# Kernel optimization log

Measured on AMD Instinct MI355X. Metric: run time of the kernel, lower is better.

Reference implementation:

```python
import math
import jax, jax.numpy as jnp
from jax import lax
import numpy as np

D_MODEL = 1024
BATCH = 4
SEQ = 8192
DEPTH = 2
DEC_BATCH = 8
DEC_SEQ = 32
PAST_LEN = 2048

CHUNK = 64
N_MEM = 256
Q_BLOCK = 128
EPS = 1e-6
N_EVEN = (DEPTH + 1) // 2
N_ODD = DEPTH // 2
H_A = 4
DK_A = 128
DV_A = 128
W_A = H_A * DV_A
H_B = 4
DK_B = 64
DV_B = 2 * DK_B
W_B = H_B * DV_B
H_X = 4
DH_X = 128
W_X = H_X * DH_X
W_C = D_MODEL
CONV_W = 31
ALIBI_SLOPES = tuple(2.0 ** (-8.0 * (h + 1) / H_B) for h in range(H_B))
SPLIT_EVEN = (H_A * DK_A, H_A * DK_A, W_A, W_A, W_A, H_A, H_A, 2 * H_B * DK_B, 2 * H_B * DK_B, W_B, W_B, W_X, W_X)
N_IN_EVEN = sum(SPLIT_EVEN)
SPLIT_ODD = (W_C, W_C, W_C, W_X, W_X)
N_IN_ODD = sum(SPLIT_ODD)


def lambda_init(layer):
    return 0.8 - 0.6 * math.exp(-0.3 * layer)


def rmsnorm(x, g):
    xf = x.astype(jnp.float32)
    y = xf * lax.rsqrt(jnp.mean(xf * xf, axis=-1, keepdims=True) + EPS)
    return (y * g.astype(jnp.float32)).astype(x.dtype)


def layernorm(x, g, b):
    xf = x.astype(jnp.float32)
    mu = jnp.mean(xf, axis=-1, keepdims=True)
    var = jnp.mean(jnp.square(xf - mu), axis=-1, keepdims=True)
    y = (xf - mu) * lax.rsqrt(var + EPS) * g.astype(jnp.float32) + b.astype(jnp.float32)
    return y.astype(x.dtype)


def split_cols(y, sizes):
    idx = [int(i) for i in np.cumsum(sizes)[:-1]]
    return jnp.split(y, idx, axis=-1)


def mlstm_chunk(state, inp):
    C0, n0, m0 = state
    q, k, v, ig, lf = inp
    L = q.shape[1]
    b = jnp.cumsum(lf, axis=1).transpose(0, 2, 1)
    it = ig.transpose(0, 2, 1)
    causal = jnp.tril(jnp.ones((L, L), dtype=bool))
    logw = jnp.where(causal, b[..., :, None] - b[..., None, :] + it[..., None, :], -jnp.inf)
    g = b + m0[..., None]
    m = jnp.maximum(g, jnp.max(logw, axis=-1))
    w_intra = jnp.exp(logw - m[..., None])
    w_inter = jnp.exp(g - m)
    s = jnp.einsum('blhd,bshd->bhls', q, k) * w_intra
    num = w_inter[..., None] * jnp.einsum('blhd,bhde->bhle', q, C0) + jnp.einsum('bhls,bshe->bhle', s, v)
    den = w_inter * jnp.einsum('blhd,bhd->bhl', q, n0) + jnp.sum(s, axis=-1)
    h = num / jnp.maximum(jnp.abs(den), jnp.exp(-m))[..., None]
    m_last = m[..., -1]
    decay = jnp.exp(g[..., -1] - m_last)
    w_end = jnp.exp(b[..., -1:] - b + it - m_last[..., None])
    C1 = decay[..., None, None] * C0 + jnp.einsum('bhs,bshd,bshe->bhde', w_end, k, v)
    n1 = decay[..., None] * n0 + jnp.einsum('bhs,bshd->bhd', w_end, k)
    return (C1, n1, m_last), h.transpose(0, 2, 1, 3)


def diff_attn_core(q, k, v, qpos, kpos, lam):
    s = jnp.einsum('bqhcd,bkhcd->bhcqk', q, k).astype(jnp.float32) * (DK_B ** -0.5)
    slopes = jnp.array(ALIBI_SLOPES, dtype=jnp.float32)
    dist = jnp.abs(qpos[:, None] - kpos[None, :]).astype(jnp.float32)
    s = s - slopes[:, None, None, None] * dist
    visible = (kpos // CHUNK)[None, :] <= (qpos // CHUNK)[:, None]
    s = jnp.where(visible, s, -jnp.inf)
    p = jax.nn.softmax(s, axis=-1)
    w = p[:, :, 0] - lam * p[:, :, 1]
    return jnp.einsum('bhqk,bkhd->bqhd', w.astype(v.dtype), v)


def diff_attn_prompt(q, k, v, lam):
    bsz, S = q.shape[0], q.shape[1]
    nb = S // Q_BLOCK
    qb = q.reshape(bsz, nb, Q_BLOCK, H_B, 2, DK_B).swapaxes(0, 1)
    kpos = jnp.arange(S)

    def block(args):
        qblk, j = args
        qpos = j * Q_BLOCK + jnp.arange(Q_BLOCK)
        return diff_attn_core(qblk, k, v, qpos, kpos, lam)

    o = lax.map(block, (qb, jnp.arange(nb)))
    return o.swapaxes(0, 1).reshape(bsz, S, H_B, DV_B)


def memory_kv(mem, g, w_kv, kg):
    bsz, M = mem.shape[0], mem.shape[1]
    kv = rmsnorm(mem, g) @ w_kv
    k, v = jnp.split(kv, 2, axis=-1)
    k = rmsnorm(k.reshape(bsz, M, H_X, DH_X), kg)
    return k, v.reshape(bsz, M, H_X, DH_X)


def cross_attn(q, mem_k, mem_v):
    bsz, L = q.shape[0], q.shape[1]
    s = jnp.einsum('blhd,bmhd->bhlm', q, mem_k.astype(q.dtype)).astype(jnp.float32) * (DH_X ** -0.5)
    p = jax.nn.softmax(s, axis=-1).astype(mem_v.dtype)
    return jnp.einsum('bhlm,bmhd->blhd', p, mem_v).reshape(bsz, L, W_X)


def even_layer(x, mem_k, mem_v, hist, norm_g, w_in, b_ig, b_fg, mlstm_g, qn_g, kn_g,
               lq1, lk1, lq2, lk2, subln_g, w_out, xq_g, lam_init):
    f32 = jnp.float32
    bsz, L = x.shape[0], x.shape[1]
    y = rmsnorm(x, norm_g) @ w_in
    aq, ak, av, ao, az, ai, af, bq, bk, bv, bz, xq, xz = split_cols(y, SPLIT_EVEN)
    qa = aq.reshape(bsz, L, H_A, DK_A).astype(f32)
    ka = ak.reshape(bsz, L, H_A, DK_A).astype(f32) * (DK_A ** -0.5)
    va = av.reshape(bsz, L, H_A, DV_A).astype(f32)
    ig = ai.astype(f32) + b_ig.astype(f32)
    lf = jax.nn.log_sigmoid(af.astype(f32) + b_fg.astype(f32))
    qb = rmsnorm(bq.reshape(bsz, L, H_B, 2, DK_B), qn_g)
    kb = rmsnorm(bk.reshape(bsz, L, H_B, 2, DK_B), kn_g)
    vb = bv.reshape(bsz, L, H_B, DV_B)
    lam = (jnp.exp(jnp.sum(lq1.astype(f32) * lk1.astype(f32)))
           - jnp.exp(jnp.sum(lq2.astype(f32) * lk2.astype(f32))) + lam_init)
    if hist is None:
        state0 = (jnp.zeros((bsz, H_A, DK_A, DV_A), f32), jnp.zeros((bsz, H_A, DK_A), f32),
                  jnp.zeros((bsz, H_A), f32))
        n_chunks = L // CHUNK

        def to_chunks(a):
            return a.reshape(bsz, n_chunks, CHUNK, *a.shape[2:]).swapaxes(0, 1)

        state1, ha = lax.scan(mlstm_chunk, state0, tuple(to_chunks(a) for a in (qa, ka, va, ig, lf)))
        ha = ha.swapaxes(0, 1).reshape(bsz, L, H_A, DV_A)
        ob = diff_attn_prompt(qb, kb, vb, lam)
    else:
        k_past, v_past, C0, n0, m0 = hist
        state1, ha = mlstm_chunk((C0.astype(f32), n0.astype(f32), m0.astype(f32)), (qa, ka, va, ig, lf))
        P = k_past.shape[1]
        k_all = jnp.concatenate([k_past.reshape(bsz, P, H_B, 2, DK_B).astype(kb.dtype), kb], axis=1)
        v_all = jnp.concatenate([v_past.astype(vb.dtype), vb], axis=1)
        ob = diff_attn_core(qb, k_all, v_all, P + jnp.arange(L), jnp.arange(P + L), lam)
    oa = rmsnorm(ha, mlstm_g) * jax.nn.sigmoid(ao.astype(f32)).reshape(bsz, L, H_A, DV_A)
    ob = rmsnorm(ob, subln_g) * (1.0 - lam_init)
    ox = cross_attn(rmsnorm(xq.reshape(bsz, L, H_X, DH_X), xq_g), mem_k, mem_v)
    mixed = jnp.concatenate([
        oa.reshape(bsz, L, W_A).astype(x.dtype) * jax.nn.silu(az),
        ob.reshape(bsz, L, W_B) * jax.nn.silu(bz),
        ox.astype(x.dtype) * jax.nn.silu(xz)], axis=-1)
    C1, n1, m1 = state1
    return x + mixed @ w_out, kb.reshape(bsz, L, H_B, 2 * DK_B), vb, C1, n1, m1


def odd_layer(x, mem_k, mem_v, conv_hist, norm_g, w_in, conv_w, conv_b, ln_g, ln_b, w_out, xq_g):
    bsz, L = x.shape[0], x.shape[1]
    y = rmsnorm(x, norm_g) @ w_in
    cu, cg, cz, xq, xz = split_cols(y, SPLIT_ODD)
    u = cu * jax.nn.sigmoid(cg)
    if conv_hist is None:
        u_pad = jnp.pad(u, ((0, 0), (CONV_W - 1, 0), (0, 0)))
    else:
        u_pad = jnp.concatenate([conv_hist.astype(u.dtype), u], axis=1)
    c = lax.conv_general_dilated(u_pad, conv_w.astype(u.dtype)[:, None, :], (1,), 'VALID',
                                 dimension_numbers=('NWC', 'WIO', 'NWC'),
                                 feature_group_count=W_C) + conv_b
    c = jax.nn.silu(layernorm(c, ln_g, ln_b))
    ox = cross_attn(rmsnorm(xq.reshape(bsz, L, H_X, DH_X), xq_g), mem_k, mem_v)
    mixed = jnp.concatenate([c * jax.nn.silu(cz), ox.astype(x.dtype) * jax.nn.silu(xz)], axis=-1)
    return x + mixed @ w_out, u_pad[:, -(CONV_W - 1):]


def setup_inputs(seed: int = 0) -> dict:
    key = jax.random.key(seed)
    keys = iter(jax.random.split(key, 48))

    def nrm(shape, scale):
        return jax.random.normal(next(keys), shape, jnp.float32) * scale

    def gain(shape):
        return 1.0 + nrm(shape, 0.02)

    d_in_a = W_A + W_B + W_X
    d_in_c = W_C + W_X
    return {
        'x_prompt': nrm((BATCH, SEQ, D_MODEL), 1.0),
        'x_sample': nrm((DEC_BATCH, DEC_SEQ, D_MODEL), 1.0),
        'mem_prompt': nrm((BATCH, N_MEM, D_MODEL), 1.0),
        'cache_xk': nrm((DEPTH, DEC_BATCH, N_MEM, H_X, DH_X), 1.0),
        'cache_xv': nrm((DEPTH, DEC_BATCH, N_MEM, H_X, DH_X), 1.0),
        'cache_k': nrm((N_EVEN, DEC_BATCH, PAST_LEN, H_B, 2 * DK_B), 1.0),
        'cache_v': nrm((N_EVEN, DEC_BATCH, PAST_LEN, H_B, DV_B), 1.0),
        'state_C': nrm((N_EVEN, DEC_BATCH, H_A, DK_A, DV_A), 0.5),
        'state_n': nrm((N_EVEN, DEC_BATCH, H_A, DK_A), 0.3),
        'state_m': nrm((N_EVEN, DEC_BATCH, H_A), 0.5),
        'state_conv': nrm((N_ODD, DEC_BATCH, CONV_W - 1, W_C), 0.5),
        'norm_g': gain((DEPTH, D_MODEL)),
        'w_in_a': nrm((N_EVEN, D_MODEL, N_IN_EVEN), D_MODEL ** -0.5),
        'b_ig': nrm((N_EVEN, H_A), 0.1),
        'b_fg': jnp.linspace(3.0, 6.0, H_A, dtype=jnp.float32)[None, :] + nrm((N_EVEN, H_A), 0.1),
        'mlstm_norm_g': gain((N_EVEN, H_A, DV_A)),
        'qn_g': gain((N_EVEN, DK_B)),
        'kn_g': gain((N_EVEN, DK_B)),
        'lam_q1': nrm((N_EVEN, DK_B), 0.1),
        'lam_k1': nrm((N_EVEN, DK_B), 0.1),
        'lam_q2': nrm((N_EVEN, DK_B), 0.1),
        'lam_k2': nrm((N_EVEN, DK_B), 0.1),
        'subln_g': gain((N_EVEN, DV_B)),
        'w_out_a': nrm((N_EVEN, d_in_a, D_MODEL), d_in_a ** -0.5),
        'w_in_c': nrm((N_ODD, D_MODEL, N_IN_ODD), D_MODEL ** -0.5),
        'conv_w': nrm((N_ODD, CONV_W, W_C), CONV_W ** -0.5),
        'conv_b': nrm((N_ODD, W_C), 0.02),
        'conv_ln_g': gain((N_ODD, W_C)),
# ... rest of the reference not shown
```

## Files before the change

kernel.hip:

```cpp
#include <hip/hip_runtime.h>
#include <hip/hip_cooperative_groups.h>
#include <stdint.h>
#include <stdio.h>
namespace cg = cooperative_groups;

typedef unsigned short u16;
using bf16x8 = __attribute__((ext_vector_type(8))) short;
using f32x4  = __attribute__((ext_vector_type(4))) float;
using f32x16 = __attribute__((ext_vector_type(16))) float;
using u32x4  = __attribute__((ext_vector_type(4))) unsigned;
using u32x2  = __attribute__((ext_vector_type(2))) unsigned;
#define LAS __attribute__((address_space(3)))
#define DEVI __device__ __forceinline__

constexpr int NTOKP = 32768, NTOKS = 256, NTOK = 33024;
constexpr int SEQ = 8192, LSAMP = 32, PAST = 2048, SKP = 2112;
constexpr size_t SEG = (size_t)NTOK * 512;
constexpr int NPAD_A = 5760;
constexpr float EPS = 1e-6f;
constexpr float LOG2E = 1.4426950408889634f;
constexpr size_t O_YP = 0, O_PXK = 33816576, O_PXV = 34865152, O_PK = 35913728, O_PV = 52690944,
  O_PC = 69468160, O_PN = 69730304, O_PM = 69732352, O_PCONV = 69732368, O_SK = 69855248, O_SV = 69986320,
  O_SC = 70117392, O_SN = 70641680, O_SM = 70645776, O_SCONV = 70645808;

// ... 348 lines not shown
      } else {
#pragma unroll
        for (int j = 0; j < 8; ++j) v[j] = v[j] * rs * g[j];
        if (!samp) { st_f8(p.out + O_PK + grow * 512 + hd * 128 + c0, v); st_bf8(p.Kb + grow * 512 + hd * 128 + c0, v); }
        else {
          const int sr = (int)grow - NTOKP, bs = sr >> 5, t = sr & 31;
          st_f8(p.out + O_SK + (size_t)sr * 512 + hd * 128 + c0, v);
          st_bf8(p.Ks + ((size_t)(bs * SKP + PAST + t)) * 512 + hd * 128 + c0, v);
        }
      }
    }
    else if (n < 32) {
      if (!samp) st_f8(p.out + O_PV + grow * 512 + hd * 128 + c0, v);
      else st_f8(p.out + O_SV + (size_t)((int)grow - NTOKP) * 512 + hd * 128 + c0, v);
    }
    else if (n < 36) {
#pragma unroll
      for (int j = 0; j < 8; ++j) v[j] = siluf_(v[j]);
      st_bf8(p.Gb + grow * 512 + hd * 128 + c0, v);
    }
    else if (n < 40) {
      float ss = 0.f;
#pragma unroll
      for (int j = 0; j < 8; ++j) ss += v[j] * v[j];
      ss += __shfl_xor(ss, 1); ss += __shfl_xor(ss, 2); ss += __shfl_xor(ss, 4); ss += __shfl_xor(ss, 8);
      const float rs = rsqrtf(ss * (1.f / 128.f) + EPS);
      const float* g = gn;
#pragma unroll
      for (int j = 0; j < 8; ++j) v[j] = v[j] * rs * g[j] * (0.08838834764831845f * LOG2E);
      st_bf8(p.Qx + grow * 512 + hd * 128 + c0, v);
    }
    else if (n < 44) {
#pragma unroll
      for (int j = 0; j < 8; ++j) v[j] = siluf_(v[j]);
      st_bf8(p.Gx + grow * 512 + hd * 128 + c0, v);
    }
    else {
      if (cgp == 0) {
        float g[8];
#pragma unroll
        for (int j = 0; j < 4; ++j) { g[j] = v[j] + gn[j]; g[4 + j] = logsigmoidf_(v[4 + j] + gn[4 + j]); }
        st_f8(p.gates + grow * 8, g);
      }
    }
  }
}

DEVI void epi_mem(const Params& p, LAS char* lds, int l, int brow, int n) {
  const LAS float* Cs = (const LAS float*)lds;
  const int tid = threadIdx.x, cgp = tid & 15, c0 = cgp * 8;
  const int hd = n & 3;
  if (n >= 4) {
    const int b = brow >> 8, m0 = brow & 255;
    store_transposed(lds, p.XVT + ((size_t)((l * 12 + b) * 4 + hd) * 128) * 256 + m0, 256, 1.f);
  }
  float gk[8];
#pragma unroll
  for (int j = 0; j < 8; ++j) gk[j] = p.in[33][l * 128 + c0 + j];
#pragma unroll 1
  for (int it = 0; it < 8; ++it) {
    const int r = it * 16 + (tid >> 4);
    const size_t grow = (size_t)brow + r;
    float v[8];
#pragma unroll
    for (int j = 0; j < 8; ++j) v[j] = Cs[r * 132 + c0 + j];
    if (n < 4) {
      float ss = 0.f;
#pragma unroll
      for (int j = 0; j < 8; ++j) ss += v[j] * v[j];
      ss += __shfl_xor(ss, 1); ss += __shfl_xor(ss, 2); ss += __shfl_xor(ss, 4); ss += __shfl_xor(ss, 8);
      const float rs = rsqrtf(ss * (1.f / 128.f) + EPS);
      const float* g = gk;
#pragma unroll
      for (int j = 0; j < 8; ++j) v[j] = v[j] * rs * g[j];
      st_f8(p.out + O_PXK + ((size_t)l * 1024 + grow) * 512 + hd * 128 + c0, v);
      const int b = (int)grow >> 8, m = (int)grow & 255;
      st_bf8(p.XK + ((size_t)((l * 12 + b) * 256 + m)) * 512 + hd * 128 + c0, v);
    } else {
      st_f8(p.out + O_PXV + ((size_t)l * 1024 + grow) * 512 + hd * 128 + c0, v);
    }
  }
}

DEVI void epi_out(const Params& p, LAS char* lds, int layer, int brow, int n) {
  const LAS float* Cs = (const LAS float*)lds;
  const int tid = threadIdx.x, cgp = tid & 15, c0 = cgp * 8;
#pragma unroll 1
  for (int hb = 0; hb < 2; ++hb) {
    float4 ra[4], rb[4];
#pragma unroll
    for (int q = 0; q < 4; ++q) {
      const size_t grow = (size_t)brow + (hb * 4 + q) * 16 + (tid >> 4);
      const float* res;
      if (layer == 0) res = (grow < NTOKP ? p.in[0] + grow * 1024 : p.in[1] + (grow - NTOKP) * 1024) + n * 128 + c0;
      else res = p.out + grow * 1024 + n * 128 + c0;
      ra[q] = reinterpret_cast<const float4*>(res)[0]; rb[q] = reinterpret_cast<const float4*>(res)[1];
    }
#pragma unroll
    for (int q = 0; q < 4; ++q) {
      const int r = (hb * 4 + q) * 16 + (tid >> 4);
      const size_t grow = (size_t)brow + r;
      float v[8];
#pragma unroll
      for (int j = 0; j < 8; ++j) v[j] = Cs[r * 132 + c0 + j];
      v[0] += ra[q].x; v[1] += ra[q].y; v[2] += ra[q].z; v[3] += ra[q].w; v[4] += rb[q].x; v[5] += rb[q].y; v[6] += rb[q].z; v[7] += rb[q].w;
      st_f8(p.out + grow * 1024 + n * 128 + c0, v);
      if (layer == 0) {
        st_bf8(p.xb + grow * 1024 + n * 128 + c0, v);
        float ss = 0.f;
#pragma unroll
        for (int j = 0; j < 8; ++j) ss += v[j] * v[j];
        ss += __shfl_xor(ss, 1); ss += __shfl_xor(ss, 2); ss += __shfl_xor(ss, 4); ss += __shfl_xor(ss, 8);
        if (cgp == 0) atomicAdd(p.ssq1 + grow, ss);
      }
    }
  }
}

DEVI void epi_in_c(const Params& p, LAS char* lds, int brow, int n) {
  const LAS float* Cs = (const LAS float*)lds;
  const int tid = threadIdx.x, cgp = tid & 15, c0 = cgp * 8;
  u16* U = p.Qa;
  u16* Gc = p.KaT;
  float gx[8];
#pragma unroll
  for (int j = 0; j < 8; ++j) gx[j] = p.in[32][128 + c0 + j];
#pragma unroll 1
  for (int it = 0; it < 8; ++it) {
    const int r = it * 16 + (tid >> 4);
    const size_t grow = (size_t)brow + r;
    float v[8];
#pragma unroll
    for (int j = 0; j < 8; ++j) v[j] = Cs[r * 132 + c0 + j];
    if (n < 16) {
      if (cgp < 8) {
        float u[8];
#pragma unroll
        for (int j = 0; j < 8; ++j) u[j] = v[j] * sigmoidf_(Cs[r * 132 + 64 + c0 + j]);
        st_bf8(U + grow * 1024 + n * 64 + c0, u);
        if (grow < NTOKP) { const int t = (int)grow & 8191, b = (int)grow >> 13; if (t >= SEQ - 30) st_f8(p.out + O_PCONV + ((size_t)(b * 30 + t - (SEQ - 30))) * 1024 + n * 64 + c0, u); }
        else { const int sr = (int)grow - NTOKP, t = sr & 31, b = sr >> 5; if (t >= 2) st_f8(p.out + O_SCONV + ((size_t)(b * 30 + t - 2)) * 1024 + n * 64 + c0, u); }
      }
    } else if (n < 24) {
#pragma unroll
      for (int j = 0; j < 8; ++j) v[j] = siluf_(v[j]);
      st_bf8(Gc + grow * 1024 + (n - 16) * 128 + c0, v);
    } else if (n < 28) {
      float ss = 0.f;
#pragma unroll
      for (int j = 0; j < 8; ++j) ss += v[j] * v[j];
      ss += __shfl_xor(ss, 1); ss += __shfl_xor(ss, 2); ss += __shfl_xor(ss, 4); ss += __shfl_xor(ss, 8);
      const float rs = rsqrtf(ss * (1.f / 128.f) + EPS);
      const float* g = gx;
#pragma unroll
      for (int j = 0; j < 8; ++j) v[j] = v[j] * rs * g[j] * (0.08838834764831845f * LOG2E);
      st_bf8(p.Qx + grow * 512 + (n - 24) * 128 + c0, v);
    } else {
#pragma unroll
      for (int j = 0; j < 8; ++j) v[j] = siluf_(v[j]);
      st_bf8(p.Gx + grow * 512 + (n - 28) * 128 + c0, v);
    }
  }
}

DEVI void gemm_core(LAS char* lds, const u16* A0, const u16* A1, const u16* A2, int lda0, int lda1, int lda2, int segK,
                    const u16* Bt, int K, int brow, int bcol, f32x16 (&acc)[4][2]) {
  const int tid = threadIdx.x, lane = tid & 63, w = tid >> 6, wr = w >> 1, wc = w & 1, r = lane & 31, h = lane >> 5;
#pragma unroll
  for (int i = 0; i < 4; ++i)
#pragma unroll
    for (int j = 0; j < 2; ++j)
#pragma unroll
      for (int e = 0; e < 16; ++e) acc[i][j][e] = 0.f;
  const int nkt = K / 64;
  auto stage = [=](int kt, int buf) __attribute__((always_inline)) {
    const int k0 = kt * 64;
    const int seg = k0 / segK;
    const u16* Ab = (seg == 0 ? A0 : (seg == 1 ? A1 : A2)) + (k0 - seg * segK);
    const int lda = (seg == 0 ? lda0 : (seg == 1 ? lda1 : lda2));
    LAS char* sa = lds + buf * 49152;
    LAS char* sb = sa + 32768;
#pragma unroll
    for (int i = 0; i < 8; ++i) {
      const int pch = i * 256 + tid, row = pch >> 3, lg = (pch & 7) ^ ((row >> 1) & 7);
      glds16(Ab + (size_t)(brow + row) * lda + lg * 8, sa + pch * 16);
    }
#pragma unroll
    for (int i = 0; i < 4; ++i) {
      const int pch = i * 256 + tid, row = pch >> 3, lg = (pch & 7) ^ ((row >> 1) & 7);
      glds16(Bt + (size_t)(bcol + row) * K + k0 + lg * 8, sb + pch * 16);
    }
  };
  lds_barrier();
  stage(0, 0);
  stage(1, 1);
  int buf = 0;
  for (int kt = 0; kt < nkt; ++kt) {
    if (kt + 1 < nkt) asm volatile("s_waitcnt vmcnt(12)" ::: "memory"); else asm volatile("s_waitcnt vmcnt(0)" ::: "memory");
    asm volatile("s_waitcnt lgkmcnt(0)" ::: "memory");
    __builtin_amdgcn_s_barrier();
    if (kt + 2 < nkt) { int nb = buf + 2; if (nb >= 3) nb -= 3; stage(kt + 2, nb); }
    const LAS char* sa = lds + buf * 49152;
    const LAS char* sb = sa + 32768;
    bf16x8 af[2][4], bfr[2][2];
#pragma unroll
    for (int i = 0; i < 4; ++i) {
      const int row = 32 * (2 * i + wr) + r, ch = h ^ ((row >> 1) & 7);
      af[0][i] = *reinterpret_cast<const LAS bf16x8*>(sa + row * 128 + ch * 16);
    }
#pragma unroll
    for (int j = 0; j < 2; ++j) {
      const int row = 32 * (2 * j + wc) + r, ch = h ^ ((row >> 1) & 7);
      bfr[0][j] = *reinterpret_cast<const LAS bf16x8*>(sb + row * 128 + ch * 16);
    }
#pragma unroll
    for (int ks = 0; ks < 4; ++ks) {
      const int cur = ks & 1, nxt = cur ^ 1;
      if (ks < 3) {
#pragma unroll
        for (int i = 0; i < 4; ++i) {
          const int row = 32 * (2 * i + wr) + r, ch = (2 * (ks + 1) + h) ^ ((row >> 1) & 7);
          af[nxt][i] = *reinterpret_cast<const LAS bf16x8*>(sa + row * 128 + ch * 16);
        }
#pragma unroll
        for (int j = 0; j < 2; ++j) {
          const int row = 32 * (2 * j + wc) + r, ch = (2 * (ks + 1) + h) ^ ((row >> 1) & 7);
          bfr[nxt][j] = *reinterpret_cast<const LAS bf16x8*>(sb + row * 128 + ch * 16);
        }
      }
#pragma unroll
      for (int i = 0; i < 4; ++i)
#pragma unroll
        for (int j = 0; j < 2; ++j) acc[i][j] = mfma32(af[cur][i], bfr[cur][j], acc[i][j]);
    }
    if (++buf == 3) buf = 0;
  }
}

DEVI void stage_all(LAS char* lds, const f32x16 (&acc)[4][2], bool scaled) {
  const int tid = threadIdx.x, lane = tid & 63, w = tid >> 6, wr = w >> 1, wc = w & 1, r = lane & 31, h = lane >> 5;
  const LAS float* RS = (const LAS float*)(lds + 135168);
#pragma unroll
  for (int i = 0; i < 4; ++i) {
    LAS float* Cs = (LAS float*)(lds + (i >> 1) * 67584);
#pragma unroll
    for (int e = 0; e < 16; ++e) {
      const int row = 32 * (2 * (i & 1) + wr) + crow(e, h);
      const float s = scaled ? RS[128 * (i >> 1) + row] : 1.f;
#pragma unroll
      for (int jj = 0; jj < 2; ++jj) Cs[row * 132 + 32 * (2 * jj + wc) + r] = acc[i][jj][e] * s;
    }
  }
}

DEVI void gemm_tile_run(const Params& p, LAS char* lds, int which, int aux, int mt, int n, f32x16 (&acc)[4][2]) {
  const int brow = mt * 256, bcol = n * 128;
  const float* rsc = nullptr; int mode = 0;
  if (which == 0) { gemm_core(lds, p.xb, p.xb, p.xb, 1024, 1024, 1024, 1024, p.WtInA, 1024, brow, bcol, acc); rsc = p.rs0; mode = 1; }
  else if (which == 1) gemm_core(lds, p.Ga, p.Gb, p.Gx, 512, 512, 512, 512, p.WtOutA, 1536, brow, bcol, acc);
  else if (which == 2) { gemm_core(lds, p.xb, p.xb, p.xb, 1024, 1024, 1024, 1024, p.WtInC, 1024, brow, bcol, acc); rsc = p.ssq1; mode = 2; }
  else if (which == 3) gemm_core(lds, p.KaT, p.KaT + 512, p.Gx, 1024, 1024, 512, 512, p.WtOutC, 1536, brow, bcol, acc);
  else { gemm_core(lds, p.memb, p.memb, p.memb, 1024, 1024, 1024, 1024, p.WtMem + (size_t)aux * 1024 * 1024, 1024, brow, bcol, acc); rsc = p.rsmem; mode = 1; }
  lds_barrier();
  if (mode) {
    float sc = rsc[brow + threadIdx.x];
    if (mode == 2) sc = rsqrtf(sc * (1.f / 1024.f) + EPS);
    ((LAS float*)(lds + 135168))[threadIdx.x] = sc;
    lds_barrier();
  }
  stage_all(lds, acc, mode != 0);
  lds_barrier();
#pragma unroll 1
  for (int sub = 0; sub < 2; ++sub) {
    LAS char* cs = lds + sub * 67584;
    const int sr = brow + 128 * sub;
    if (which == 0) epi_in_a(p, cs, sr, n);
    else if (which == 1) epi_out(p, cs, 0, sr, n);
    else if (which == 2) epi_in_c(p, cs, sr, n);
    else if (which == 3) epi_out(p, cs, 1, sr, n);
    else epi_mem(p, cs, aux, sr, n);
  }
}

template <int which>
DEVI void phase_gemm(const Params& p, LAS char* lds) {
  constexpr int nN = (which == 0 ? 45 : (which == 2 ? 32 : 8));
  constexpr int ntiles = 128 * nN;
  const int G = gridDim.x;
  const int xcd = blockIdx.x & 7, lb = blockIdx.x >> 3, slots = G >> 3;
  f32x16 acc[4][2];
  int round = 0, t_extra = blockIdx.x;
  bool main_done = false;
  for (;;) {
    int mt, n;
    if (!main_done) {
      const int q = lb + slots * round; ++round;
      const int L = 32 * (xcd + 8 * (q >> 5)) + (q & 31);
      if (L >= ntiles) { main_done = true; continue; }
      const int mg = L / (8 * nN), rem = L - mg * 8 * nN;
      n = rem >> 3; mt = mg * 8 + (rem & 7);
    } else {
      if (t_extra >= nN) break;
      mt = 128; n = t_extra; t_extra += G;
    }
    gemm_tile_run(p, lds, which, 0, mt, n, acc);
  }
  if (which == 0) {
    for (int t = G - 1 - (int)blockIdx.x; t < 64; t += G) gemm_tile_run(p, lds, 4, t >> 5, (t >> 3) & 3, t & 7, acc);
  }
}

template <bool DIFF>
DEVI void attn_block(LAS char* lds, const u16* Q, const u16* Kg, const u16* VT, int ldv, int j0, int ntiles, int nwact,
                           int qpos0, int nkeys, float slope2, float M2, float lam, const float* subg, u16* G) {
  const int tid = threadIdx.x, lane = tid & 63, w = tid >> 6, r = lane & 31, h = lane >> 5;
  const bool act = w < nwact;
  const int qpos = qpos0 + 32 * w + r;
  const int cw = (qpos0 + 32 * w) >> 6;
  bf16x8 qf[8];
#pragma unroll
  for (int i = 0; i < 8; ++i) qf[i] = ldg8(Q + (size_t)(32 * w + r) * 512 + 16 * i + 8 * h);
  f32x16 O0[4], O1[4];
#pragma unroll
  for (int e = 0; e < 4; ++e)
#pragma unroll
    for (int i = 0; i < 16; ++i) { O0[e][i] = 0.f; O1[e][i] = 0.f; }
  float l0 = 0.f, l1 = 0.f;
  f32x16 cinit, zero16;
#pragma unroll
  for (int i = 0; i < 16; ++i) { cinit[i] = slope2 * (float)klocal(i, h); zero16[i] = 0.f; }
  const float tq = -slope2 * (float)qpos - M2;
  const int prow = pi32(r);

  auto stage = [=](int j, int buf) __attribute__((always_inline)) {
    LAS char* kb = lds + buf * 32768;
#pragma unroll
    for (int i = 0; i < 4; ++i) {
      const int pch = i * 256 + tid;
      { const int row = pch >> 4, ph = pch & 15, lg = ph ^ (row & 15);
        glds16(Kg + (size_t)(j * 64 + row) * 512 + lg * 8, kb + pch * 16); }
      { const int row = pch >> 3, ph = pch & 7, lg = ph ^ ((row >> 1) & 7);
        glds16(VT + (size_t)row * ldv + j * 64 + lg * 8, kb + 16384 + pch * 16); }
    }
  };
  __syncthreads();
  stage(j0, 0);
  asm volatile("s_waitcnt vmcnt(0)" ::: "memory");
  __syncthreads();
  for (int j = j0; j < ntiles; ++j) {
    const int buf = (j - j0) & 1;
    if (j + 1 < ntiles) stage(j + 1, buf ^ 1);
    {
      const LAS char* kb = lds + buf * 32768;
      const LAS char* vb = kb + 16384;
      const bool fast = DIFF && (j < cw);
#pragma unroll
      for (int kt = 0; kt < 2; ++kt) {
        const int krow = 32 * kt + prow;
        const LAS char* krp = kb + krow * 256;
        bf16x8 P0[2], P1[2];
        if (DIFF) {
#pragma unroll
          for (int c = 0; c < 2; ++c) {
            f32x16 s;
            if (fast) {
              s = cinit;
#pragma unroll
              for (int ks = 0; ks < 4; ++ks) {
                const int ch = (2 * (4 * c + ks) + h) ^ (krow & 15);
                s = mfma32(*reinterpret_cast<const LAS bf16x8*>(krp + ch * 16), qf[4 * c + ks], s);
              }
              const float t = tq + slope2 * (float)(j * 64 + kt * 32);
#pragma unroll
              for (int i = 0; i < 16; ++i) s[i] = __builtin_amdgcn_exp2f(s[i] + t);
            } else {
              s = zero16;
#pragma unroll
              for (int ks = 0; ks < 4; ++ks) {
                const int ch = (2 * (4 * c + ks) + h) ^ (krow & 15);
                s = mfma32(*reinterpret_cast<const LAS bf16x8*>(krp + ch * 16), qf[4 * c + ks], s);
              }
#pragma unroll
              for (int i = 0; i < 16; ++i) {
// ... 239 lines not shown
      al[2 * lane] = __expf(A0 + mprev - mn0); be[2 * lane] = __expf(B0 - mn0);
      al[2 * lane + 1] = __expf(A1 + mn0 - mn1); be[2 * lane + 1] = __expf(B1 - mn1);
      ms[2 * lane] = mprev; ms[2 * lane + 1] = mn0;
      if (lane == 63) ms[128] = mn1;
    }
    __syncthreads();
    if (part == 0) {
      if (tid < 129) p.mtab[bh * 129 + tid] = ms[tid];
      if (tid == 0) p.out[O_PM + bh] = ms[128];
    }
    u16* base = p.xb + (size_t)bh * 128 * 16384 + part * 512 + tid * 2;
    float c0 = 0.f, c1 = 0.f;
    for (int c = 0; c < 128; c += 8) {
      unsigned v[8];
#pragma unroll
      for (int j = 0; j < 8; ++j) v[j] = *reinterpret_cast<const unsigned*>(base + (size_t)(c + j) * 16384);
#pragma unroll
      for (int j = 0; j < 8; ++j) {
        *reinterpret_cast<unsigned*>(base + (size_t)(c + j) * 16384) = cvtpk(c0, c1);
        const float a_ = al[c + j], b_ = be[c + j];
        c0 = a_ * c0 + b_ * bflo(v[j]); c1 = a_ * c1 + b_ * bfhi(v[j]);
      }
    }
    { const int idx = part * 512 + tid * 2, e = idx >> 7, d = idx & 127;
      p.out[O_PC + ((size_t)bh * 128 + d) * 128 + e] = c0;
      p.out[O_PC + ((size_t)bh * 128 + d + 1) * 128 + e] = c1; }
    if (part == 0 && tid < 128) {
      float n = 0.f;
      for (int c = 0; c < 128; c += 16) {
        float nv[16];
#pragma unroll
        for (int j = 0; j < 16; ++j) nv[j] = p.nhat[((size_t)bh * 128 + c + j) * 128 + tid];
#pragma unroll
        for (int j = 0; j < 16; ++j) {
          p.nstate[((size_t)bh * 128 + c + j) * 128 + tid] = n;
          n = al[c + j] * n + be[c + j] * nv[j];
        }
      }
      p.out[O_PN + bh * 128 + tid] = n;
    }
  }
}

DEVI void m3_item(const Params& p, LAS char* lds, int item) {
  const int bh = item >> 7, c = item & 127, b = bh >> 2, hd = bh & 3;
  const size_t row0 = (size_t)b * SEQ + c * 64;
  __syncthreads();
  mlstm_out<2>(lds, p.gates + row0 * 8, hd, p.Qa + row0 * 512 + hd * 128, p.Ka + row0 * 512 + hd * 128,
               p.VaT + (size_t)bh * 128 * SEQ + c * 64, SEQ, p.xb + (size_t)item * 16384, p.nstate + (size_t)item * 128,
               p.mtab[bh * 129 + c], p.in[15] + hd * 128, p.Ga + row0 * 512 + hd * 128);
}

DEVI void ms_item(const Params& p, LAS char* lds, int bh) {
  const int tid = threadIdx.x, lane = tid & 63, w = tid >> 6, r = lane & 31, h = lane >> 5;
  const int b = bh >> 2, hd = bh & 3;
  const size_t row0 = (size_t)NTOKP + b * 32;
  const float m0 = p.in[9][bh];
  const float* n0 = p.in[8] + bh * 128;
  const u16* KTs = p.KaT + (size_t)NTOKP * 512 + (size_t)bh * 128 * 32;
  const u16* VTs = p.VaT + (size_t)NTOKP * 512 + (size_t)bh * 128 * 32;
  __syncthreads();
  mlstm_out<1>(lds, p.gates + row0 * 8, hd, p.Qa + row0 * 512 + hd * 128, p.Ka + row0 * 512 + hd * 128, VTs, 32,
               p.C0sT + (size_t)bh * 16384, n0, m0, p.in[15] + hd * 128, p.Ga + row0 * 512 + hd * 128);
  f32x16 acc[4]; float nh, bL, amax;
  mlstm_local<1>(lds, p.gates + row0 * 8, hd, KTs, VTs, 32, acc, nh, bL, amax);
  const float mlast = bL + fmaxf(m0, amax);
  const float decay = __expf(bL + m0 - mlast), beta = __expf(bL + amax - mlast);
#pragma unroll
  for (int et = 0; et < 4; ++et)
#pragma unroll
    for (int i = 0; i < 16; ++i) {
      const int d = 32 * w + crow(i, h), e = 32 * et + r;
      const size_t o = ((size_t)bh * 128 + d) * 128 + e;
      p.out[O_SC + o] = decay * p.in[7][o] + beta * acc[et][i];
    }
  if (h == 0) { const int d = 32 * w + r; p.out[O_SN + bh * 128 + d] = decay * n0[d] + beta * nh; }
  if (tid == 0) p.out[O_SM + bh] = mlast;
}

DEVI void phase_conv(const Params& p, LAS char* lds) {
  const int tid = threadIdx.x, lane = tid & 63, w = tid >> 6;
  const u16* U = p.Qa; u16* Gc = p.KaT;
  LAS u16* win = (LAS u16*)lds;
  LAS float* cs = (LAS float*)(lds + 20480);
  LAS float* st = (LAS float*)(lds + 20480 + 32768);
  for (int tile = blockIdx.x; tile < NTOK / 8; tile += gridDim.x) {
    const int row0 = tile * 8;
    const bool samp = row0 >= NTOKP;
    int t0, bs = 0;
    if (!samp) t0 = row0 & 8191; else { const int sr = row0 - NTOKP; bs = sr >> 5; t0 = sr & 31; }
    const int seqbase = row0 - t0;
#pragma unroll 1
    for (int cgp = 0; cgp < 4; ++cgp) {
      __syncthreads();
      for (int pch = tid; pch < 38 * 32; pch += 256) {
        const int rr = pch >> 5, ch = pch & 31, t = t0 - 30 + rr;
        u32x4 v = {0, 0, 0, 0};
        if (t >= 0) v = *reinterpret_cast<const u32x4*>(U + (size_t)(seqbase + t) * 1024 + cgp * 256 + ch * 8);
        else if (samp) {
          const float4* sc = reinterpret_cast<const float4*>(p.in[10] + ((size_t)(bs * 30 + 30 + t)) * 1024 + cgp * 256 + ch * 8);
          const float4 a = sc[0], c = sc[1];
          v = u32x4{cvtpk(a.x, a.y), cvtpk(a.z, a.w), cvtpk(c.x, c.y), cvtpk(c.z, c.w)};
        }
        *reinterpret_cast<LAS u32x4*>(win + rr * 256 + ch * 8) = v;
      }
      __syncthreads();
      const int chn = cgp * 256 + tid;
      float wv[38], cw[31];
#pragma unroll
      for (int rr = 0; rr < 38; ++rr) wv[rr] = bf2f(win[rr * 256 + tid]);
#pragma unroll
      for (int j = 0; j < 31; ++j) cw[j] = p.in[25][j * 1024 + chn];
      const float cb = p.in[26][chn];
#pragma unroll
      for (int i = 0; i < 8; ++i) {
        float a = cb;
#pragma unroll
        for (int j = 0; j < 31; ++j) a += cw[j] * wv[i + j];
        cs[i * 1024 + chn] = a;
      }
    }
    __syncthreads();
#pragma unroll
    for (int q = 0; q < 2; ++q) {
      const int i = 2 * w + q;
      float a1 = 0.f, a2 = 0.f;
#pragma unroll
      for (int k = 0; k < 16; ++k) { const float v = cs[i * 1024 + lane + 64 * k]; a1 += v; a2 += v * v; }
      a1 = wsum(a1); a2 = wsum(a2);
      if (lane == 0) {
        const float mu = a1 * (1.f / 1024.f);
        const float var = fmaxf(a2 * (1.f / 1024.f) - mu * mu, 0.f);
        st[2 * i] = mu; st[2 * i + 1] = rsqrtf(var + EPS);
      }
    }
    __syncthreads();
#pragma unroll 1
    for (int cgp = 0; cgp < 4; ++cgp) {
      const int chn = cgp * 256 + tid;
      const float lg = p.in[27][chn], lb = p.in[28][chn];
      u16 gv[8];
#pragma unroll
      for (int i = 0; i < 8; ++i) gv[i] = Gc[(size_t)(row0 + i) * 1024 + chn];
#pragma unroll
      for (int i = 0; i < 8; ++i) {
        const float y = (cs[i * 1024 + chn] - st[2 * i]) * st[2 * i + 1] * lg + lb;
        Gc[(size_t)(row0 + i) * 1024 + chn] = f2bf(siluf_(y) * bf2f(gv[i]));
      }
    }
  }
}

struct AttnConst { float M2d, M2x, lam; };
DEVI AttnConst attn_consts(const Params& p, int layer) {
  const int lane = threadIdx.x & 63;
  AttnConst c;
  const float gq = max_abs64(p.in[16], 64, lane), gk = max_abs64(p.in[17], 64, lane);
  float kd = 0.f, kx = 0.f;
  for (int i = lane; i < (int)gridDim.x * 4; i += 64) { kd = fmaxf(kd, p.kmaxp[i]); kx = fmaxf(kx, p.kmaxp[1024 * (1 + layer) + i]); }
  kd = wmax(kd); kx = wmax(kx);
  c.M2d = (8.f * gq * 0.125f * LOG2E) * fmaxf(8.f * gk, sqrtf(kd)) * 1.01f;
  const float xq = max_abs64(p.in[32] + layer * 128, 128, lane), xk = max_abs64(p.in[33] + layer * 128, 128, lane);
  c.M2x = (11.313708f * xq * 0.08838834764831845f * LOG2E) * fmaxf(11.313708f * xk, sqrtf(kx)) * 1.01f;
  float d1 = p.in[18][lane] * p.in[19][lane], d2 = p.in[20][lane] * p.in[21][lane];
  d1 = wsum(d1); d2 = wsum(d2);
  c.lam = __expf(d1) - __expf(d2) + 0.2f;
  return c;
}

DEVI void cross_item(const Params& p, LAS char* lds, int layer, int it, float M2x) {
  const int hd = it & 3;
  size_t row0; int mb, nw;
  if (it < 1024) { const int rb = it >> 2; row0 = (size_t)rb * 128; mb = rb >> 6; nw = 4; }
  else { const int bs = (it - 1024) >> 2; row0 = (size_t)NTOKP + bs * 32; mb = 4 + bs; nw = 1; }
  attn_block<false>(lds, p.Qx + row0 * 512 + hd * 128, p.XK + ((size_t)(layer * 12 + mb) * 256) * 512 + hd * 128,
                    p.XVT + ((size_t)((layer * 12 + mb) * 4 + hd) * 128) * 256, 256, 0, 4, nw, 0, 256, 0.f, M2x, 0.f, nullptr,
                    p.Gx + row0 * 512 + hd * 128);
}

DEVI void diff_item(const Params& p, LAS char* lds, int it, float M2d, float lam) {
  const bool pr = it < 1024;
  const int hd = pr ? 3 - (it >> 8) : (it - 1024) & 3;
  const int qb = pr ? 63 - ((it >> 2) & 63) : 0;
  const int b = pr ? (it & 3) : (it - 1024) >> 2;
  const int bh = b * 4 + hd;
  const size_t row0 = pr ? (size_t)b * SEQ + qb * 128 : (size_t)NTOKP + b * 32;
  const float slope2 = exp2f(-2.f * (hd + 1)) * LOG2E;
  const u16* Kp = pr ? p.Kb + (size_t)b * SEQ * 512 + hd * 128 : p.Ks + (size_t)b * SKP * 512 + hd * 128;
  const u16* Vp = pr ? p.VbT + (size_t)bh * 128 * SEQ : p.VsT + (size_t)bh * 128 * SKP;
  const int qpos0 = pr ? qb * 128 : PAST;
  const float kcut = (float)qpos0 - (2.f * M2d + 64.f) / slope2;
  int j0 = (int)floorf((kcut - 63.f) * (1.f / 64.f));
  j0 = max(j0, 0);
  attn_block<true>(lds, p.Qb + row0 * 512 + hd * 128, Kp, Vp, pr ? SEQ : SKP, j0, pr ? 2 * qb + 2 : 33, pr ? 4 : 1,
                   qpos0, pr ? SEQ : PAST + 32, slope2, M2d, lam, p.in[22], p.Gb + row0 * 512 + hd * 128);
}

DEVI int snake(int k, int g, int G) { return (k & 1) ? (k * G + (G - 1 - g)) : (k * G + g); }

constexpr int NPHASE = 9;
DEVI void run_phase(const Params& p, LAS char* lds, int ph) {
  const int G = gridDim.x, g = blockIdx.x;
  switch (ph) {
    case 0: phase_prep(p); break;
    case 1: phase_gemm<0>(p, lds); break;
    case 2: {
      const AttnConst c = attn_consts(p, 0);
      for (int it = g; it < 1056; it += G) cross_item(p, lds, 0, it, c.M2x);
      for (int it = g; it < 2048; it += G) m1_item(p, lds, it);
    } break;
    case 3: {
      const AttnConst c = attn_consts(p, 0);
      (void)c;
      phase_scan(p, lds);
    } break;
    case 4: {
      const AttnConst c = attn_consts(p, 0);
      unsigned* qhead = reinterpret_cast<unsigned*>(p.kmaxp + 3 * 1024) + 16;
      volatile LAS int* slot = (volatile LAS int*)(lds + LDS_BYTES - 16);
      for (;;) {
        __syncthreads();
        if (threadIdx.x == 0) *slot = (int)__hip_atomic_fetch_add(qhead, 1u, __ATOMIC_RELAXED, __HIP_MEMORY_SCOPE_AGENT);
        __syncthreads();
        const int it = *slot;
        if (it >= 1056) break;
        diff_item(p, lds, it, c.M2d, c.lam);
      }
      for (;;) {
        __syncthreads();
        if (threadIdx.x == 0) *slot = (int)__hip_atomic_fetch_add(qhead + 16, 1u, __ATOMIC_RELAXED, __HIP_MEMORY_SCOPE_AGENT);
        __syncthreads();
        const int it = *slot;
// ... 106 lines not shown
```

Before: 3.142 ms.

## Prefetch residuals in output epilogue, pipeline conv window loads, retile GEMM grouping

The output-projection epilogue now loads all residual rows for both 128-row halves into registers before staging the accumulators, so global latency overlaps LDS staging. The depthwise conv phase keeps its weights in registers across tiles and double-buffers the input window, fetching the next channel group while the current one is computed. The GEMM tile swizzle groups 4 M-tiles instead of 8. These raise register pressure and may lower occupancy, and the swizzle change alters L2 reuse.

```diff
diff --git a/kernel.hip b/kernel.hip
--- a/kernel.hip
+++ b/kernel.hip
@@ -454,37 +454,36 @@
   }
 }
 
-DEVI void epi_out(const Params& p, LAS char* lds, int layer, int brow, int n) {
+DEVI void load_resid(const Params& p, int layer, int brow, int n, float4 (&ra)[8], float4 (&rb)[8]) {
+  const int tid = threadIdx.x, c0 = (tid & 15) * 8;
+#pragma unroll
+  for (int it = 0; it < 8; ++it) {
+    const size_t grow = (size_t)brow + it * 16 + (tid >> 4);
+    const float* res;
+    if (layer == 0) res = (grow < NTOKP ? p.in[0] + grow * 1024 : p.in[1] + (grow - NTOKP) * 1024) + n * 128 + c0;
+    else res = p.out + grow * 1024 + n * 128 + c0;
+    ra[it] = reinterpret_cast<const float4*>(res)[0]; rb[it] = reinterpret_cast<const float4*>(res)[1];
+  }
+}
+DEVI void epi_out(const Params& p, LAS char* lds, int layer, int brow, int n, const float4 (&ra)[8], const float4 (&rb)[8]) {
   const LAS float* Cs = (const LAS float*)lds;
   const int tid = threadIdx.x, cgp = tid & 15, c0 = cgp * 8;
-#pragma unroll 1
-  for (int hb = 0; hb < 2; ++hb) {
-    float4 ra[4], rb[4];
-#pragma unroll
-    for (int q = 0; q < 4; ++q) {
-      const size_t grow = (size_t)brow + (hb * 4 + q) * 16 + (tid >> 4);
-      const float* res;
-      if (layer == 0) res = (grow < NTOKP ? p.in[0] + grow * 1024 : p.in[1] + (grow - NTOKP) * 1024) + n * 128 + c0;
-      else res = p.out + grow * 1024 + n * 128 + c0;
-      ra[q] = reinterpret_cast<const float4*>(res)[0]; rb[q] = reinterpret_cast<const float4*>(res)[1];
-    }
-#pragma unroll
-    for (int q = 0; q < 4; ++q) {
-      const int r = (hb * 4 + q) * 16 + (tid >> 4);
-      const size_t grow = (size_t)brow + r;
-      float v[8];
-#pragma unroll
-      for (int j = 0; j < 8; ++j) v[j] = Cs[r * 132 + c0 + j];
-      v[0] += ra[q].x; v[1] += ra[q].y; v[2] += ra[q].z; v[3] += ra[q].w; v[4] += rb[q].x; v[5] += rb[q].y; v[6] += rb[q].z; v[7] += rb[q].w;
-      st_f8(p.out + grow * 1024 + n * 128 + c0, v);
-      if (layer == 0) {
-        st_bf8(p.xb + grow * 1024 + n * 128 + c0, v);
-        float ss = 0.f;
-#pragma unroll
-        for (int j = 0; j < 8; ++j) ss += v[j] * v[j];
-        ss += __shfl_xor(ss, 1); ss += __shfl_xor(ss, 2); ss += __shfl_xor(ss, 4); ss += __shfl_xor(ss, 8);
-        if (cgp == 0) atomicAdd(p.ssq1 + grow, ss);
-      }
+#pragma unroll
+  for (int q = 0; q < 8; ++q) {
+    const int r = q * 16 + (tid >> 4);
+    const size_t grow = (size_t)brow + r;
+    float v[8];
+#pragma unroll
+    for (int j = 0; j < 8; ++j) v[j] = Cs[r * 132 + c0 + j];
+    v[0] += ra[q].x; v[1] += ra[q].y; v[2] += ra[q].z; v[3] += ra[q].w; v[4] += rb[q].x; v[5] += rb[q].y; v[6] += rb[q].z; v[7] += rb[q].w;
+    st_f8(p.out + grow * 1024 + n * 128 + c0, v);
+    if (layer == 0) {
+      st_bf8(p.xb + grow * 1024 + n * 128 + c0, v);
+      float ss = 0.f;
+#pragma unroll
+      for (int j = 0; j < 8; ++j) ss += v[j] * v[j];
+      ss += __shfl_xor(ss, 1); ss += __shfl_xor(ss, 2); ss += __shfl_xor(ss, 4); ss += __shfl_xor(ss, 8);
+      if (cgp == 0) atomicAdd(p.ssq1 + grow, ss);
     }
   }
 }
@@ -640,6 +639,16 @@
     ((LAS float*)(lds + 135168))[threadIdx.x] = sc;
     lds_barrier();
   }
+  if (which == 1 || which == 3) {
+    float4 ra0[8], rb0[8], ra1[8], rb1[8];
+    load_resid(p, which == 1 ? 0 : 1, brow, n, ra0, rb0);
+    load_resid(p, which == 1 ? 0 : 1, brow + 128, n, ra1, rb1);
+    stage_all(lds, acc, false);
+    lds_barrier();
+    epi_out(p, lds, which == 1 ? 0 : 1, brow, n, ra0, rb0);
+    epi_out(p, lds + 67584, which == 1 ? 0 : 1, brow + 128, n, ra1, rb1);
+    return;
+  }
   stage_all(lds, acc, mode != 0);
   lds_barrier();
 #pragma unroll 1
@@ -647,9 +656,7 @@
     LAS char* cs = lds + sub * 67584;
     const int sr = brow + 128 * sub;
     if (which == 0) epi_in_a(p, cs, sr, n);
-    else if (which == 1) epi_out(p, cs, 0, sr, n);
     else if (which == 2) epi_in_c(p, cs, sr, n);
-    else if (which == 3) epi_out(p, cs, 1, sr, n);
     else epi_mem(p, cs, aux, sr, n);
   }
 }
@@ -669,8 +676,8 @@
       const int q = lb + slots * round; ++round;
       const int L = 32 * (xcd + 8 * (q >> 5)) + (q & 31);
       if (L >= ntiles) { main_done = true; continue; }
-      const int mg = L / (8 * nN), rem = L - mg * 8 * nN;
-      n = rem >> 3; mt = mg * 8 + (rem & 7);
+      const int mg = L / (4 * nN), rem = L - mg * 4 * nN;
+      n = rem >> 2; mt = mg * 4 + (rem & 3);
     } else {
       if (t_extra >= nN) break;
       mt = 128; n = t_extra; t_extra += G;
@@ -1076,45 +1083,78 @@
   const int tid = threadIdx.x, lane = tid & 63, w = tid >> 6;
   const u16* U = p.Qa; u16* Gc = p.KaT;
   LAS u16* win = (LAS u16*)lds;
-  LAS float* cs = (LAS float*)(lds + 20480);
-  LAS float* st = (LAS float*)(lds + 20480 + 32768);
-  for (int tile = blockIdx.x; tile < NTOK / 8; tile += gridDim.x) {
+  LAS float* cs = (LAS float*)(lds + 40960);
+  LAS float* st = (LAS float*)(lds + 40960 + 32768);
+  float cw[4][31], cb[4], lg[4], lb[4];
+#pragma unroll
+  for (int c = 0; c < 4; ++c) {
+    const int chn = c * 256 + tid;
+#pragma unroll
+    for (int j = 0; j < 31; ++j) cw[c][j] = p.in[25][j * 1024 + chn];
+    cb[c] = p.in[26][chn]; lg[c] = p.in[27][chn]; lb[c] = p.in[28][chn];
+  }
+  const int ntile = NTOK / 8;
+  auto fetch = [=](int tile, int cgp, u32x4 (&rg)[5]) __attribute__((always_inline)) {
     const int row0 = tile * 8;
     const bool samp = row0 >= NTOKP;
-    int t0, bs = 0;
-    if (!samp) t0 = row0 & 8191; else { const int sr = row0 - NTOKP; bs = sr >> 5; t0 = sr & 31; }
+    const int t0 = samp ? ((row0 - NTOKP) & 31) : (row0 & 8191);
+    const int bs = samp ? ((row0 - NTOKP) >> 5) : 0;
     const int seqbase = row0 - t0;
-#pragma unroll 1
-    for (int cgp = 0; cgp < 4; ++cgp) {
-      __syncthreads();
-      for (int pch = tid; pch < 38 * 32; pch += 256) {
-        const int rr = pch >> 5, ch = pch & 31, t = t0 - 30 + rr;
-        u32x4 v = {0, 0, 0, 0};
+#pragma unroll
+    for (int q = 0; q < 5; ++q) {
+      const int pch = tid + 256 * q, rr = pch >> 5, ch = pch & 31, t = t0 - 30 + rr;
+      u32x4 v = {0, 0, 0, 0};
+      if (pch < 38 * 32) {
         if (t >= 0) v = *reinterpret_cast<const u32x4*>(U + (size_t)(seqbase + t) * 1024 + cgp * 256 + ch * 8);
         else if (samp) {
           const float4* sc = reinterpret_cast<const float4*>(p.in[10] + ((size_t)(bs * 30 + 30 + t)) * 1024 + cgp * 256 + ch * 8);
           const float4 a = sc[0], c = sc[1];
           v = u32x4{cvtpk(a.x, a.y), cvtpk(a.z, a.w), cvtpk(c.x, c.y), cvtpk(c.z, c.w)};
         }
-        *reinterpret_cast<LAS u32x4*>(win + rr * 256 + ch * 8) = v;
-      }
+      }
+      rg[q] = v;
+    }
+  };
+  auto commit = [=](int buf, const u32x4 (&rg)[5]) __attribute__((always_inline)) {
+#pragma unroll
+    for (int q = 0; q < 5; ++q) {
+      const int pch = tid + 256 * q;
+      if (pch < 38 * 32) *reinterpret_cast<LAS u32x4*>(win + buf * (38 * 256) + (pch >> 5) * 256 + (pch & 31) * 8) = rg[q];
+    }
+  };
+  int tile = blockIdx.x;
+  if (tile >= ntile) return;
+  u32x4 rg[5];
+  __syncthreads();
+  fetch(tile, 0, rg);
+  commit(0, rg);
+  __syncthreads();
+  for (; tile < ntile; tile += gridDim.x) {
+    const int row0 = tile * 8;
+    const int ntl = tile + gridDim.x;
+#pragma unroll
+    for (int cgp = 0; cgp < 4; ++cgp) {
+      const bool more = (cgp < 3) || (ntl < ntile);
+      if (more) fetch(cgp < 3 ? tile : ntl, cgp < 3 ? cgp + 1 : 0, rg);
+      const LAS u16* wb = win + (cgp & 1) * (38 * 256);
+      float wv[38];
+#pragma unroll
+      for (int rr = 0; rr < 38; ++rr) wv[rr] = bf2f(wb[rr * 256 + tid]);
+#pragma unroll
+      for (int i = 0; i < 8; ++i) {
+        float a = cb[cgp];
+#pragma unroll
+        for (int j = 0; j < 31; ++j) a += cw[cgp][j] * wv[i + j];
+        cs[i * 1024 + cgp * 256 + tid] = a;
+      }
+      if (more) commit((cgp + 1) & 1, rg);
       __syncthreads();
-      const int chn = cgp * 256 + tid;
-      float wv[38], cw[31];
-#pragma unroll
-      for (int rr = 0; rr < 38; ++rr) wv[rr] = bf2f(win[rr * 256 + tid]);
-#pragma unroll
-      for (int j = 0; j < 31; ++j) cw[j] = p.in[25][j * 1024 + chn];
-      const float cb = p.in[26][chn];
-#pragma unroll
-      for (int i = 0; i < 8; ++i) {
-        float a = cb;
-#pragma unroll
-        for (int j = 0; j < 31; ++j) a += cw[j] * wv[i + j];
-        cs[i * 1024 + chn] = a;
-      }
-    }
-    __syncthreads();
+    }
+    u16 gv[4][8];
+#pragma unroll
+    for (int c = 0; c < 4; ++c)
+#pragma unroll
+      for (int i = 0; i < 8; ++i) gv[c][i] = Gc[(size_t)(row0 + i) * 1024 + c * 256 + tid];
 #pragma unroll
     for (int q = 0; q < 2; ++q) {
       const int i = 2 * w + q;
@@ -1129,19 +1169,16 @@
       }
     }
     __syncthreads();
-#pragma unroll 1
-    for (int cgp = 0; cgp < 4; ++cgp) {
-      const int chn = cgp * 256 + tid;
-      const float lg = p.in[27][chn], lb = p.in[28][chn];
-      u16 gv[8];
-#pragma unroll
-      for (int i = 0; i < 8; ++i) gv[i] = Gc[(size_t)(row0 + i) * 1024 + chn];
+#pragma unroll
+    for (int c = 0; c < 4; ++c) {
+      const int chn = c * 256 + tid;
 #pragma unroll
       for (int i = 0; i < 8; ++i) {
-        const float y = (cs[i * 1024 + chn] - st[2 * i]) * st[2 * i + 1] * lg + lb;
-        Gc[(size_t)(row0 + i) * 1024 + chn] = f2bf(siluf_(y) * bf2f(gv[i]));
-      }
-    }
+        const float y = (cs[i * 1024 + chn] - st[2 * i]) * st[2 * i + 1] * lg[c] + lb[c];
+        Gc[(size_t)(row0 + i) * 1024 + chn] = f2bf(siluf_(y) * bf2f(gv[c][i]));
+      }
+    }
+    __syncthreads();
   }
 }
 
```

Result: faster. 2.974 ms (-5.4%).
